# Kernel tuning notes

Hardware: AMD Instinct MI355X
Metric: run time of the kernel (lower is better)

The kernel has to match this reference:

```python
"""Hybrid streaming encoder trunk: one inference step for two request groups sharing weights.

Each of DEPTH layers:
  xn = RMSNorm(x)
  z  = xn @ W_in   (single combined projection; columns partitioned into
       [u_A | v_A | B | C | h | gate_A | gate_B])
  Mixer A (gMLP spatial gating, 128-position chunks, GMLP_GROUPS head groups):
       u, v = GELU(u_A), LayerNorm(GELU(v_A));  a = u * (tril(W_s[g]) v + b_s[g])
  Mixer B (short gated convolution): bconv = B * causal_depthwise_conv3(C * h)
  merge: m = sigmoid(gate_A) * (a @ W_pA) + sigmoid(gate_B) * (bconv @ W_pB)
  x = x + m @ W_o
  x = x + SwiGLU(RMSNorm(x))
Final RMSNorm.

Inputs:
  x_prompt   (BATCH, SEQ, D_MODEL)         first SEQ frames of new streams (positions 0..SEQ-1)
  x_sample   (DEC_BATCH, DEC_SEQ, D_MODEL) next frames of running streams (positions PAST_LEN..)
  state_conv (DEPTH, DEC_BATCH, CONV_WIDTH-1, WIDTH_B)  last 2 conv-input rows (C*h) per layer
  weights (see setup_inputs)
Outputs (tuple):
  y_prompt          (BATCH, SEQ, D_MODEL)
  y_sample          (DEC_BATCH, DEC_SEQ, D_MODEL)
  new_conv_prompt   (DEPTH, BATCH, CONV_WIDTH-1, WIDTH_B)       conv state left by the prompt group
  new_conv_sample   (DEPTH, DEC_BATCH, CONV_WIDTH-1, WIDTH_B)   updated conv state of the sample group
  new_gmlp_v_sample (DEPTH, DEC_BATCH, DEC_SEQ, WIDTH_A)        v rows of the new (partial) gMLP chunk
"""
import jax, jax.numpy as jnp
from jax import lax
import numpy as np

D_MODEL = 1024
BATCH = 32
SEQ = 2048
DEPTH = 4
DEC_BATCH = 32
DEC_SEQ = 32

GMLP_CHUNK = 128
GMLP_GROUPS = 8
WIDTH_A = D_MODEL
GMLP_HEAD = WIDTH_A // GMLP_GROUPS
WIDTH_B = D_MODEL
CONV_WIDTH = 3
D_FF = ((8 * D_MODEL // 3 + 255) // 256) * 256
EPS = 1e-6
SPLITS = (WIDTH_A, WIDTH_A, WIDTH_B, WIDTH_B, WIDTH_B, D_MODEL, D_MODEL)
IN_COLS = sum(SPLITS)
SPLIT_IDX = tuple(int(i) for i in np.cumsum(SPLITS)[:-1])


def rmsnorm(x, g):
    xf = x.astype(jnp.float32)
    r = lax.rsqrt(jnp.mean(xf * xf, axis=-1, keepdims=True) + EPS)
    return (xf * r).astype(x.dtype) * g


def layernorm(x, g, b):
    xf = x.astype(jnp.float32)
    mu = jnp.mean(xf, axis=-1, keepdims=True)
    var = jnp.mean(jnp.square(xf - mu), axis=-1, keepdims=True)
    return ((xf - mu) * lax.rsqrt(var + EPS)).astype(x.dtype) * g + b


def spatial_gate(v, w_s, b_s):
    """Causal per-group position mixing inside 128-position chunks.
    v: (B, L, WIDTH_A), chunks start at position 0 of v. w_s: (G, 128, 128), b_s: (G, 128)."""
    bsz, L, _ = v.shape
    n_chunks = -(-L // GMLP_CHUNK)
    pad = n_chunks * GMLP_CHUNK - L
    vp = jnp.pad(v, ((0, 0), (0, pad), (0, 0)))
    vr = vp.reshape(bsz, n_chunks, GMLP_CHUNK, GMLP_GROUPS, GMLP_HEAD)
    mask = jnp.tril(jnp.ones((GMLP_CHUNK, GMLP_CHUNK), dtype=bool))
    ws = jnp.where(mask[None], w_s, jnp.zeros_like(w_s))
    out = jnp.einsum('gij,bcjgd->bcigd', ws, vr) + b_s.T[None, None, :, :, None]
    return out.reshape(bsz, n_chunks * GMLP_CHUNK, WIDTH_A)[:, :L]


def mixer(xn, conv_prev, w_in, ln_g, ln_b, w_s, b_s, conv_w, w_pa, w_pb, w_o):
    """xn: (B, L, D); conv_prev: (B, 2, WIDTH_B). Returns (out, new conv rows, v rows)."""
    z = xn @ w_in
    u_a, v_a, bg, cg, hh, ga, gb = jnp.split(z, SPLIT_IDX, axis=-1)
    u = jax.nn.gelu(u_a, approximate=False)
    v = layernorm(jax.nn.gelu(v_a, approximate=False), ln_g, ln_b)
    a = u * spatial_gate(v, w_s, b_s)
    L = xn.shape[1]
    xc = jnp.concatenate([conv_prev, cg * hh], axis=1)
    conv = conv_w[0] * xc[:, :L] + conv_w[1] * xc[:, 1:L + 1] + conv_w[2] * xc[:, 2:]
    bconv = bg * conv
    m = jax.nn.sigmoid(ga) * (a @ w_pa) + jax.nn.sigmoid(gb) * (bconv @ w_pb)
    return m @ w_o, xc[:, -(CONV_WIDTH - 1):], v


def swiglu(x, w_gate, w_up, w_down):
    return (jax.nn.silu(x @ w_gate) * (x @ w_up)) @ w_down


def trunk(x, conv_states, norm_mix, w_in, ln_g, ln_b, w_s, b_s, conv_w,
          w_pa, w_pb, w_o, norm_ffn, w_gate, w_up, w_down, norm_final):
    new_conv, new_v = [], []
    for l in range(DEPTH):
        mo, c_new, v_rows = mixer(rmsnorm(x, norm_mix[l]), conv_states[l], w_in[l], ln_g[l], ln_b[l],
                                  w_s[l], b_s[l], conv_w[l], w_pa[l], w_pb[l], w_o[l])
        x = x + mo
        x = x + swiglu(rmsnorm(x, norm_ffn[l]), w_gate[l], w_up[l], w_down[l])
        new_conv.append(c_new)
        new_v.append(v_rows)
    return rmsnorm(x, norm_final), jnp.stack(new_conv), jnp.stack(new_v)


def setup_inputs(seed: int = 0) -> dict:
    key = jax.random.key(seed)
    ks = jax.random.split(key, 20)
    f32 = jnp.float32
    def nrm(k, shape, scale):
        return jax.random.normal(k, shape, f32) * scale
    return {
        "x_prompt": nrm(ks[0], (BATCH, SEQ, D_MODEL), 1.0),
        "x_sample": nrm(ks[1], (DEC_BATCH, DEC_SEQ, D_MODEL), 1.0),
        "state_conv": nrm(ks[2], (DEPTH, DEC_BATCH, CONV_WIDTH - 1, WIDTH_B), 1.0),
        "norm_mix": 1.0 + nrm(ks[3], (DEPTH, D_MODEL), 0.02),
        "w_in": nrm(ks[4], (DEPTH, D_MODEL, IN_COLS), D_MODEL ** -0.5),
        "gmlp_ln_g": 1.0 + nrm(ks[5], (DEPTH, WIDTH_A), 0.02),
        "gmlp_ln_b": nrm(ks[6], (DEPTH, WIDTH_A), 0.02),
        "w_s": nrm(ks[7], (DEPTH, GMLP_GROUPS, GMLP_CHUNK, GMLP_CHUNK), GMLP_CHUNK ** -0.5),
        "b_s": 1.0 + nrm(ks[8], (DEPTH, GMLP_GROUPS, GMLP_CHUNK), 0.02),
        "conv_w": nrm(ks[9], (DEPTH, CONV_WIDTH, WIDTH_B), CONV_WIDTH ** -0.5),
        "w_pa": nrm(ks[10], (DEPTH, WIDTH_A, D_MODEL), WIDTH_A ** -0.5),
        "w_pb": nrm(ks[11], (DEPTH, WIDTH_B, D_MODEL), WIDTH_B ** -0.5),
        "w_o": nrm(ks[12], (DEPTH, D_MODEL, D_MODEL), 0.5 * D_MODEL ** -0.5),
        "norm_ffn": 1.0 + nrm(ks[13], (DEPTH, D_MODEL), 0.02),
        "w_gate": nrm(ks[14], (DEPTH, D_MODEL, D_FF), D_MODEL ** -0.5),
        "w_up": nrm(ks[15], (DEPTH, D_MODEL, D_FF), D_MODEL ** -0.5),
        "w_down": nrm(ks[16], (DEPTH, D_FF, D_MODEL), 0.5 * D_FF ** -0.5),
        "norm_final": 1.0 + nrm(ks[17], (D_MODEL,), 0.02),
    }


def reference(x_prompt, x_sample, state_conv, norm_mix, w_in, gmlp_ln_g, gmlp_ln_b, w_s, b_s,
              conv_w, w_pa, w_pb, w_o, norm_ffn, w_gate, w_up, w_down, norm_final):
    params = (norm_mix, w_in, gmlp_ln_g, gmlp_ln_b, w_s, b_s, conv_w,
              w_pa, w_pb, w_o, norm_ffn, w_gate, w_up, w_down, norm_final)
    zero_conv = jnp.zeros((DEPTH, x_prompt.shape[0], CONV_WIDTH - 1, WIDTH_B), dtype=x_prompt.dtype)
    y_prompt, new_conv_prompt, _ = trunk(x_prompt, zero_conv, *params)
    y_sample, new_conv_sample, new_gmlp_v_sample = trunk(x_sample, state_conv, *params)
    return (y_prompt, y_sample, new_conv_prompt, new_conv_sample, new_gmlp_v_sample)
```

## Files before the change

### kernel.hip

```cpp
#include <hip/hip_runtime.h>
#include <hip/hip_cooperative_groups.h>
#include <cstdio>
#include <cstdint>
namespace cg = cooperative_groups;

#ifndef PHASE_MASK
#define PHASE_MASK 511
#endif
#ifndef PROBE_DUP
#define PROBE_DUP 0
#endif
#ifndef MK_MULTI
#define MK_MULTI 0
#endif

constexpr int MP = 65536, MS = 1024, MT = MP + MS, DM = 1024, NL = 4, DFF = 2816, NIN = 7168;
constexpr float EPS = 1e-6f;
constexpr size_t OUT_YS = (size_t)MP * DM, OUT_NCP = OUT_YS + (size_t)MS * DM, OUT_NCS = OUT_NCP + (size_t)NL * 32 * 2 * DM, OUT_V = OUT_NCS + (size_t)NL * 32 * 2 * DM;
constexpr size_t OUT_TOTAL = OUT_V + (size_t)NL * 32 * 32 * DM;

constexpr size_t MiB = (size_t)1 << 20;
constexpr size_t WS_SSQM = 0, WS_SSQF = 5 * MiB, WS_LNS = 10 * MiB;
constexpr size_t WS_CTL = 20 * MiB, CTL_BYTES = 16384;
constexpr size_t WS_W = 24 * MiB;
// ... 25 lines not shown

struct StaticOrder {
    int nM, nN, nwg, G, c, ntot;
    __host__ __device__ void init(int M, int N, int G_, int c_) { nM = MP / BM; nN = N / BM; nwg = nM * nN; G = G_; c = c_; ntot = nwg + 2 * ((M / BM) - nM) * nN; }
    __host__ __device__ bool next(int i, Unit& u) const {
        const long L = (long)i * G + c; if (L >= ntot) return false;
        if (L >= nwg) { const int h = (int)L - nwg, hp = h / nN; u.pn = h - hp * nN; u.pm = nM + (hp >> 1); u.half = 1; u.rbase = u.pm * BM + (hp & 1) * HALF; return true; }
        int wgid = (int)L; { const int q = nwg / NXCD, r = nwg % NXCD, xcd = wgid % NXCD, off = wgid / NXCD; wgid = (xcd < r ? xcd * (q + 1) : r * (q + 1) + (xcd - r) * q) + off; }
        const int nig = WGM * nN, gid = wgid / nig, fm = gid * WGM, gsz = (nM - fm) < WGM ? (nM - fm) : WGM;
        u.pm = fm + ((wgid % nig) % gsz); u.pn = (wgid % nig) / gsz; u.half = 0; u.rbase = u.pm * BM; return true;
    }
    __device__ __forceinline__ void a_ready(const Unit&) const {}
    __device__ __forceinline__ void done(const Unit&) const {}
};

__device__ __forceinline__ unsigned cvt_pk_bf16(float lo, float hi) { unsigned r; asm volatile("v_cvt_pk_bf16_f32 %0, %1, %2" : "=v"(r) : "v"(lo), "v"(hi)); return r; }
__device__ __forceinline__ float bf_lo(unsigned w) { return __uint_as_float(w << 16); }
__device__ __forceinline__ float bf_hi(unsigned w) { return __uint_as_float(w & 0xffff0000u); }
__device__ __forceinline__ f32x2 gelu_pk(f32x2 v) {
    const f32x2 av = __builtin_elementwise_abs(v), d = av * 0.2316418882f + 1.0f;
    f32x2 t; t.x = __builtin_amdgcn_rcpf(d.x); t.y = __builtin_amdgcn_rcpf(d.y);
    f32x2 q = t * 0.5307027145f + (-0.7265760135f); q = q * t + 0.7107068705f; q = q * t + (-0.142248368f); q = q * t + 0.127414796f; q = q * t;
    const f32x2 s = (v * v) * (-0.72134752044f);
    f32x2 e; e.x = __builtin_amdgcn_exp2f(s.x); e.y = __builtin_amdgcn_exp2f(s.y);
    const f32x2 m = v * (q * e), r = v - m;
    f32x2 o; o.x = v.x < 0.f ? m.x : r.x; o.y = v.y < 0.f ? m.y : r.y; return o;
}
__device__ __forceinline__ f32x4 gelu4(f32x4 v) { const f32x2 a = gelu_pk((f32x2){v[0], v[1]}), b = gelu_pk((f32x2){v[2], v[3]}); return (f32x4){a.x, a.y, b.x, b.y}; }
__device__ __forceinline__ float sigmoidf_(float x) { return __builtin_amdgcn_rcpf(1.0f + __builtin_amdgcn_exp2f(x * -1.44269504f)); }
__device__ __forceinline__ f32x4 sigmoid4(f32x4 v) { return (f32x4){sigmoidf_(v[0]), sigmoidf_(v[1]), sigmoidf_(v[2]), sigmoidf_(v[3])}; }
// ... 15 lines not shown
}
__device__ __forceinline__ f32x4 unpk_lo(u32x4 w) { return (f32x4){bf_lo(w[0]), bf_hi(w[0]), bf_lo(w[1]), bf_hi(w[1])}; }
__device__ __forceinline__ f32x4 unpk_hi(u32x4 w) { return (f32x4){bf_lo(w[2]), bf_hi(w[2]), bf_lo(w[3]), bf_hi(w[3])}; }

struct EpiA {
    static constexpr bool PERM = true, AFTER_DRAIN = false; static constexpr int NVM = 16;

    bf16_t* AB; bf16_t* GV; bf16_t* CH; const float* ssq; float* lns;
    __device__ __forceinline__ void operator()(const f32x4 (&acc)[2][2][4][2], const Unit& u, int wr, int wc, int fr, int fq) const {
        const int row0 = u.rbase + wr * 64 + fr, cw = wc * 32 + 8 * fq, pn = u.pn;
        float rsv[2][4]; wave_rstd(ssq, u.rbase + wr * 64, fr + 16 * fq, fr, rsv);
        if (pn < 4) {
#pragma unroll
            for (int ai = 0; ai < 2; ++ai)
#pragma unroll
                for (int m = 0; m < 4; ++m) { if (ai == 1 && u.half) continue; const int row = row0 + ai * HALF + m * 16; const float rs = rsv[ai][m]; bf16_t* rowp = AB + (size_t)row * 2048 + pn * 256 + cw;
#pragma unroll
                    for (int bj = 0; bj < 2; ++bj) *(u32x4*)(rowp + bj * HALF) = pack8(gelu4(acc[ai][bj][m][0] * rs), gelu4(acc[ai][bj][m][1] * rs)); }
        } else if (pn < 8) {
#pragma unroll
            for (int ai = 0; ai < 2; ++ai)
#pragma unroll
                for (int m = 0; m < 4; ++m) { if (ai == 1 && u.half) continue; const int row = row0 + ai * HALF + m * 16; const float rs = rsv[ai][m]; bf16_t* rowp = GV + (size_t)row * 1024 + (pn - 4) * 256 + cw;
                    float s = 0.f, q = 0.f;
#pragma unroll
                    for (int bj = 0; bj < 2; ++bj) { const u32x4 w = pack8(gelu4(acc[ai][bj][m][0] * rs), gelu4(acc[ai][bj][m][1] * rs)); *(u32x4*)(rowp + bj * HALF) = w;
#pragma unroll
                        for (int e = 0; e < 4; ++e) { const float a = bf_lo(w[e]), b = bf_hi(w[e]); s += a + b; q += a * a + b * b; } }
                    s += __shfl_xor(s, 16); s += __shfl_xor(s, 32); q += __shfl_xor(q, 16); q += __shfl_xor(q, 32);
                    if (fq == 0) *(f32x2*)(lns + ((size_t)row * 16 + (pn - 4) * 4 + wc) * 2) = (f32x2){s, q}; }
        } else if (pn < 12) {
#pragma unroll
            for (int ai = 0; ai < 2; ++ai)
#pragma unroll
                for (int m = 0; m < 4; ++m) { if (ai == 1 && u.half) continue; const int row = row0 + ai * HALF + m * 16; const float rs = rsv[ai][m]; bf16_t* rowp = AB + (size_t)row * 2048 + 1024 + (pn - 8) * 256 + cw;
#pragma unroll
                    for (int bj = 0; bj < 2; ++bj) *(u32x4*)(rowp + bj * HALF) = pack8(acc[ai][bj][m][0] * rs, acc[ai][bj][m][1] * rs); }
        } else {
#pragma unroll
            for (int ai = 0; ai < 2; ++ai)
#pragma unroll
                for (int m = 0; m < 4; ++m) { if (ai == 1 && u.half) continue; const int row = row0 + ai * HALF + m * 16; const float rs = rsv[ai][m]; const float rs2 = rs * rs;
                    *(u32x4*)(CH + (size_t)row * 1024 + (pn - 12) * 128 + cw) = pack8(acc[ai][0][m][0] * acc[ai][1][m][0] * rs2, acc[ai][0][m][1] * acc[ai][1][m][1] * rs2); }
        }
    }
};
struct EpiC {
    static constexpr bool PERM = true, AFTER_DRAIN = false; static constexpr int NVM = 16;

    bf16_t* T;
    __device__ __forceinline__ void operator()(const f32x4 (&acc)[2][2][4][2], const Unit& u, int wr, int wc, int fr, int fq) const {
        const int row0 = u.rbase + wr * 64 + fr, cw = u.pn * 256 + wc * 32 + 8 * fq;
// ... 15 lines not shown
#pragma unroll
        for (int m = 0; m < 4; ++m) { const bf16_t* tp = T + (size_t)(row0 + m * 16) * 2048 + cw; tt[m][0] = *(const u32x4*)tp; tt[m][1] = *(const u32x4*)(tp + 1024); }
        float rsv[2][4]; wave_rstd(ssq, u.rbase + wr * 64, fr + 16 * fq, fr, rsv);
#pragma unroll
        for (int ai = 0; ai < 2; ++ai) {
            if (ai == 1 && u.half) break;
            if (ai == 1) {
#pragma unroll
                for (int m = 0; m < 4; ++m) { const bf16_t* tp = T + (size_t)(row0 + HALF + m * 16) * 2048 + cw; tt[m][0] = *(const u32x4*)tp; tt[m][1] = *(const u32x4*)(tp + 1024); } }
#pragma unroll
            for (int m = 0; m < 4; ++m) { const int row = row0 + ai * HALF + m * 16; const float rs = rsv[ai][m];
                const u32x4 t1 = tt[m][0], t2 = tt[m][1];
                const f32x4 a0 = sigmoid4(acc[ai][0][m][0] * rs), a1 = sigmoid4(acc[ai][0][m][1] * rs), b0 = sigmoid4(acc[ai][1][m][0] * rs), b1 = sigmoid4(acc[ai][1][m][1] * rs);
                const f32x4 p0 = {bf_lo(t1[0]), bf_hi(t1[0]), bf_lo(t1[1]), bf_hi(t1[1])}, p1 = {bf_lo(t1[2]), bf_hi(t1[2]), bf_lo(t1[3]), bf_hi(t1[3])};
                const f32x4 q0 = {bf_lo(t2[0]), bf_hi(t2[0]), bf_lo(t2[1]), bf_hi(t2[1])}, q1 = {bf_lo(t2[2]), bf_hi(t2[2]), bf_lo(t2[3]), bf_hi(t2[3])};
                *(u32x4*)(MM + (size_t)row * 1024 + cw) = pack8(a0 * p0 + b0 * q0, a1 * p1 + b1 * q1); }
            asm volatile("" ::: "memory");
        }
    }
};
struct EpiRes {
    static constexpr bool PERM = true, AFTER_DRAIN = false; static constexpr int NVM = 24;

    bf16_t* xb; float* ssq;
    __device__ __forceinline__ void operator()(const f32x4 (&acc)[2][2][4][2], const Unit& u, int wr, int wc, int fr, int fq) const {
        const int row0 = u.rbase + wr * 64 + fr, cw = u.pn * BM + wc * 32 + 8 * fq;
#pragma unroll
        for (int ai = 0; ai < 2; ++ai) {
            if (ai == 1 && u.half) break;
            u32x4 xo[4][2];
#pragma unroll
            for (int m = 0; m < 4; ++m)
#pragma unroll
                for (int bj = 0; bj < 2; ++bj) xo[m][bj] = *(const u32x4*)(xb + (size_t)(row0 + ai * HALF + m * 16) * DM + cw + bj * HALF);
#pragma unroll
            for (int m = 0; m < 4; ++m) { const int row = row0 + ai * HALF + m * 16; float q = 0.f;
#pragma unroll
                for (int bj = 0; bj < 2; ++bj) { const u32x4 w = pack8(acc[ai][bj][m][0] + unpk_lo(xo[m][bj]), acc[ai][bj][m][1] + unpk_hi(xo[m][bj]));
                    *(u32x4*)(xb + (size_t)row * DM + cw + bj * HALF) = w;
#pragma unroll
                    for (int e = 0; e < 4; ++e) { const float a = bf_lo(w[e]), b = bf_hi(w[e]); q += a * a + b * b; } }
                q += __shfl_xor(q, 16); q += __shfl_xor(q, 32);
                if (fq == 0) ssq[(size_t)row * 16 + u.pn * 4 + wc] = q; }
            asm volatile("" ::: "memory");
        }
    }
};
struct EpiF {
    static constexpr bool PERM = true, AFTER_DRAIN = false; static constexpr int NVM = 16;

    bf16_t* H; const float* ssq;
    __device__ __forceinline__ void operator()(const f32x4 (&acc)[2][2][4][2], const Unit& u, int wr, int wc, int fr, int fq) const {
        const int row0 = u.rbase + wr * 64 + fr, cw = u.pn * 128 + wc * 32 + 8 * fq;
        float rsv[2][4]; wave_rstd(ssq, u.rbase + wr * 64, fr + 16 * fq, fr, rsv);
#pragma unroll
        for (int ai = 0; ai < 2; ++ai)
#pragma unroll
            for (int m = 0; m < 4; ++m) { if (ai == 1 && u.half) continue; const int row = row0 + ai * HALF + m * 16; const float rs = rsv[ai][m];
                const f32x4 g0 = acc[ai][0][m][0] * rs, g1 = acc[ai][0][m][1] * rs, u0 = acc[ai][1][m][0] * rs, u1 = acc[ai][1][m][1] * rs;
                *(u32x4*)(H + (size_t)row * DFF + cw) = pack8(g0 * sigmoid4(g0) * u0, g1 * sigmoid4(g1) * u1); }
    }
};

#ifndef PG8_SP2
#define PG8_SP2 true
#endif
#ifndef PG8_ALIGN
#define PG8_ALIGN true
#endif
template <class Epi, class Sched, bool SP2 = PG8_SP2, bool ALIGN_EPI = PG8_ALIGN>
__device__ __forceinline__ void gemm_phase(PG8_LAS unsigned char* lds, const Gemm g, const Sched& S, const Epi& E) {
    int tid = threadIdx.x; asm volatile("" : "+v"(tid));
    const int wid = __builtin_amdgcn_readfirstlane(tid >> 6), lane = tid & 63, wr = wid >> 2, wc = wid & 3, fr = lane & 15, fq = lane >> 4;
    const int K = g.K, nt = K / BK, lda = g.lda;
    unsigned voffA[2], voffB[2];
#pragma unroll
    for (int i = 0; i < 2; ++i) { int R, C; stage_rc(tid * 16 + i * 8192, R, C); const int Rb = Epi::PERM ? ((R & ~31) + perm32(R & 31)) : R;
        voffA[i] = (unsigned)(R * lda + C) * 2u; voffB[i] = (unsigned)(Rb * K + C) * 2u; }
    const size_t kstep = (size_t)(BK * 2);
    const size_t hstepA = (size_t)HALF * lda * 2, hstepB = (size_t)HALF * K * 2;
    const size_t tstepA = 2 * hstepA, tstepB = 2 * hstepB;
    const unsigned ldsw = (unsigned)wid * 1024u;
    const int aoff = lds_byte(wr * 64 + fr, fq * 8), boff = lds_byte(wc * 32 + fr, fq * 8);
#define PG8_SA(b, h) (((b) * 2 + (h)) * HTB)
#define PG8_SB(b, h) ((4 + (b) * 2 + (h)) * HTB)
#define PG8_STAGE(bufoff, gbase, voff) do { _Pragma("unroll") for (int _i = 0; _i < 2; ++_i) \
        __builtin_amdgcn_global_load_lds((const unsigned*)((const char*)(gbase) + (voff)[_i]), (PG8_LAS unsigned*)(lds + (bufoff) + ldsw + _i * 8192), 16, 0, 0); } while (0)
#define PG8_LDA(dst, b, h) do { _Pragma("unroll") for (int m = 0; m < 4; ++m) _Pragma("unroll") for (int k = 0; k < 2; ++k) dst[m][k] = *(const PG8_LAS bf16x8*)(lds + PG8_SA(b, h) + aoff + m * 2048 + k * 1024); } while (0)
#define PG8_LDB(dst, b, h) do { _Pragma("unroll") for (int n = 0; n < 2; ++n) _Pragma("unroll") for (int k = 0; k < 2; ++k) dst[n][k] = *(const PG8_LAS bf16x8*)(lds + PG8_SB(b, h) + boff + n * 2048 + k * 1024); } while (0)
#define PG8_MMA(ai, bj, At, Bt) do { __builtin_amdgcn_s_setprio(1); _Pragma("unroll") for (int m = 0; m < 4; ++m) _Pragma("unroll") for (int n = 0; n < 2; ++n) _Pragma("unroll") for (int k = 0; k < 2; ++k) \
        acc[ai][bj][m][n] = __builtin_amdgcn_mfma_f32_16x16x32_bf16(Bt[n][k], At[m][k], acc[ai][bj][m][n], 0, 0, 0); __builtin_amdgcn_s_setprio(0); } while (0)
#define PG8_WAIT_V(n) asm volatile("s_waitcnt vmcnt(" #n ")" ::: "memory")
#define PG8_WAIT_L(n) asm volatile("s_waitcnt lgkmcnt(" #n ")" ::: "memory")
#define PG8_WAIT_V8X do { if constexpr (Epi::NVM >= 24) asm volatile("s_cmp_eq_u32 %0, 0\n\ts_cbranch_scc1 1f\n\ts_waitcnt vmcnt(8)\n1:\n\ts_waitcnt vmcnt(32)" :: "s"(t) : "scc", "memory"); \
        else asm volatile("s_cmp_eq_u32 %0, 0\n\ts_cbranch_scc1 1f\n\ts_waitcnt vmcnt(8)\n1:\n\ts_waitcnt vmcnt(24)" :: "s"(t) : "scc", "memory"); } while (0)
#define PG8_BAR __builtin_amdgcn_s_barrier()
#define PG8_SCHED __builtin_amdgcn_sched_barrier(0)
#define PG8_APTR(u) ((const char*)g.A + (size_t)((u).rbase) * lda * 2 + (((u).pn >= g.asplit_pn) ? (size_t)g.asplit_off * 2 : (size_t)0))
    Unit cur, nxt; int ui = 0;
    if (!S.next(0, cur)) return;
    f32x4 acc[2][2][4][2];
#pragma unroll
    for (int a = 0; a < 2; ++a)
#pragma unroll
        for (int b = 0; b < 2; ++b)
#pragma unroll
            for (int m = 0; m < 4; ++m)
#pragma unroll
                for (int n = 0; n < 2; ++n) acc[a][b][m][n] = (f32x4){0.f, 0.f, 0.f, 0.f};
    bf16x8 At[4][2], B0[2][2], B1[2][2];
    const char* cA = PG8_APTR(cur); const char* cB = (const char*)g.Bt + (size_t)cur.pn * tstepB;
    S.a_ready(cur);
    if constexpr (SP2) {
// ... 79 lines not shown
}
}

using pg8::bf16_t; using pg8::f32x4; using pg8::u32x4; using pg8::u32x2; using pg8::bf16x8;
using pg8::cvt_pk_bf16; using pg8::bf_lo; using pg8::bf_hi;

struct Params {
    const float* x_prompt; const float* x_sample; const float* state_conv; const float* norm_mix; const float* w_in; const float* ln_g; const float* ln_b;
    const float* w_s; const float* b_s; const float* conv_w; const float* w_pa; const float* w_pb; const float* w_o; const float* norm_ffn;
    const float* w_gate; const float* w_up; const float* w_down; const float* norm_final;
    float* out; unsigned char* ws; int ph_lo, ph_hi;
};
constexpr int LDS_BYTES = pg8::STAGE_BYTES + 256;
constexpr int NPHASE = 2 + 7 * NL;

__device__ __forceinline__ void transpose_tile(const float* __restrict__ src, int ld, int k0, int col0, const float* __restrict__ scale, bf16_t* __restrict__ dst, int K, float* t, int tid) {
    const int r = tid >> 4, c4 = tid & 15;
#pragma unroll
    for (int pass = 0; pass < 2; ++pass) { const int k = r + 32 * pass; const f32x4 v = *(const f32x4*)(src + (size_t)(k0 + k) * ld + col0 + 4 * c4); const float s = scale ? scale[k0 + k] : 1.0f;
        t[k * 65 + 4 * c4 + 0] = v[0] * s; t[k * 65 + 4 * c4 + 1] = v[1] * s; t[k * 65 + 4 * c4 + 2] = v[2] * s; t[k * 65 + 4 * c4 + 3] = v[3] * s; }
    __syncthreads();
    const int n = tid >> 3, kc = tid & 7; u32x4 w;
    w.x = cvt_pk_bf16(t[(8 * kc + 0) * 65 + n], t[(8 * kc + 1) * 65 + n]); w.y = cvt_pk_bf16(t[(8 * kc + 2) * 65 + n], t[(8 * kc + 3) * 65 + n]);
    w.z = cvt_pk_bf16(t[(8 * kc + 4) * 65 + n], t[(8 * kc + 5) * 65 + n]); w.w = cvt_pk_bf16(t[(8 * kc + 6) * 65 + n], t[(8 * kc + 7) * 65 + n]);
    *(u32x4*)(dst + (size_t)n * K + k0 + 8 * kc) = w;
    __syncthreads();
}
constexpr int IT_WIN = (NIN / 64) * 16, IT_WPAB = 32 * 16, IT_WO = 16 * 16, IT_WGU = (2 * DFF / 64) * 16, IT_WD = 16 * (DFF / 64), IT_LAYER = IT_WIN + IT_WPAB + IT_WO + IT_WGU + IT_WD;

__device__ __forceinline__ void p0_prologue(const Params& p, float* ldsf, int layer, int first, bool misc) {
    unsigned char* ws = p.ws;
    float* ssqm = (float*)(ws + WS_SSQM);
    int tid = threadIdx.x; asm volatile("" : "+v"(tid));
    const int G = gridDim.x, b = blockIdx.x;
    for (int it = b - first; it >= 0 && it < IT_LAYER; it += G - first) {
        const int l = layer; int r = it; unsigned char* lw = ws + WS_W + (size_t)l * LW_BYTES;
        if (r < IT_WIN) { const int ntile = r >> 4, kt = r & 15, n0 = ntile * 64; int col;
            if (n0 < 3072) col = n0; else if (n0 < 5120) { const int t = n0 - 3072; col = ((t & 128) ? 4096 : 3072) + (t >> 8) * 128 + (t & 127); } else { const int t = n0 - 5120; col = ((t & 128) ? 6144 : 5120) + (t >> 8) * 128 + (t & 127); }
            transpose_tile(p.w_in + (size_t)l * DM * NIN, NIN, kt * 64, col, p.norm_mix + l * DM, (bf16_t*)(lw + LW_WIN) + (size_t)n0 * DM, DM, ldsf, tid); continue; }
        r -= IT_WIN;
        if (r < IT_WPAB) { const int ntile = r >> 4, kt = r & 15, n0 = ntile * 64;
            const float* src = (n0 < 1024) ? p.w_pa + (size_t)l * DM * DM : p.w_pb + (size_t)l * DM * DM;
            transpose_tile(src, DM, kt * 64, n0 & 1023, nullptr, (bf16_t*)(lw + LW_WPAB) + (size_t)n0 * DM, DM, ldsf, tid); continue; }
        r -= IT_WPAB;
        if (r < IT_WO) { const int ntile = r >> 4, kt = r & 15, n0 = ntile * 64;
            transpose_tile(p.w_o + (size_t)l * DM * DM, DM, kt * 64, n0, nullptr, (bf16_t*)(lw + LW_WO) + (size_t)n0 * DM, DM, ldsf, tid); continue; }
        r -= IT_WO;
        if (r < IT_WGU) { const int ntile = r >> 4, kt = r & 15, n0 = ntile * 64;
            const float* src = ((n0 & 128) ? p.w_up : p.w_gate) + (size_t)l * DM * DFF; const int col = (n0 >> 8) * 128 + (n0 & 127);
            transpose_tile(src, DFF, kt * 64, col, p.norm_ffn + l * DM, (bf16_t*)(lw + LW_WGU) + (size_t)n0 * DM, DM, ldsf, tid); continue; }
        r -= IT_WGU;
        { const int ntile = r / (DFF / 64), kt = r % (DFF / 64), n0 = ntile * 64;
            transpose_tile(p.w_down + (size_t)l * DFF * DM, DM, kt * 64, n0, nullptr, (bf16_t*)(lw + LW_WD) + (size_t)n0 * DFF, DFF, ldsf, tid); }
    }
    if (!misc) return;
    for (int i = b * 512 + tid; i < NL * 8 * 128 * 128; i += G * 512) {
        const int l = i >> 17, rem = i & 131071, ii = (rem >> 7) & 127, jj = rem & 127;
        const float* wsrc = p.w_s + (size_t)(i - rem);
        const int grp = rem >> 14;
        unsigned char* lw = ws + WS_W + (size_t)l * LW_BYTES;
        const float vp = (jj <= ii) ? p.w_s[i] : 0.f;
        const float vs = ((ii >> 5) == (jj >> 5) && (jj & 31) <= (ii & 31)) ? wsrc[grp * 16384 + (ii & 31) * 128 + (jj & 31)] : 0.f;
        ((bf16_t*)(lw + LW_WSP))[rem] = (bf16_t)(cvt_pk_bf16(vp, 0.f) & 0xffffu);
        ((bf16_t*)(lw + LW_WSS))[rem] = (bf16_t)(cvt_pk_bf16(vs, 0.f) & 0xffffu);
    }
    { const int wave = tid >> 6, lane = tid & 63; bf16_t* xb = (bf16_t*)(ws + WS_XB);
      for (int row = b * 8 + wave; row < MT; row += 2 * G * 8) {
          const int row2 = row + G * 8; const bool has2 = row2 < MT;
          const float* xr = (row < MP) ? p.x_prompt + (size_t)row * DM : p.x_sample + (size_t)(row - MP) * DM;
          const float* xr2 = has2 ? ((row2 < MP) ? p.x_prompt + (size_t)row2 * DM : p.x_sample + (size_t)(row2 - MP) * DM) : xr;
          f32x4 v[4], v2[4];
#pragma unroll
          for (int j = 0; j < 4; ++j) { v[j] = *(const f32x4*)(xr + 4 * (lane + 64 * j)); v2[j] = *(const f32x4*)(xr2 + 4 * (lane + 64 * j)); }
          float q = 0.f, q2 = 0.f;
#pragma unroll
          for (int j = 0; j < 4; ++j) { q += (v[j][0] * v[j][0] + v[j][1] * v[j][1]) + (v[j][2] * v[j][2] + v[j][3] * v[j][3]); q2 += (v2[j][0] * v2[j][0] + v2[j][1] * v2[j][1]) + (v2[j][2] * v2[j][2] + v2[j][3] * v2[j][3]);
              u32x2 w; w.x = cvt_pk_bf16(v[j][0], v[j][1]); w.y = cvt_pk_bf16(v[j][2], v[j][3]); *(u32x2*)(xb + (size_t)row * DM + 4 * (lane + 64 * j)) = w;
              if (has2) { u32x2 w2; w2.x = cvt_pk_bf16(v2[j][0], v2[j][1]); w2.y = cvt_pk_bf16(v2[j][2], v2[j][3]); *(u32x2*)(xb + (size_t)row2 * DM + 4 * (lane + 64 * j)) = w2; } }
#pragma unroll
          for (int o = 32; o >= 1; o >>= 1) { q += __shfl_xor(q, o); q2 += __shfl_xor(q2, o); }
          if (lane < 4) { ((f32x4*)(ssqm + (size_t)row * 16))[lane] = (f32x4){lane == 0 ? q : 0.f, 0.f, 0.f, 0.f};
              if (has2) ((f32x4*)(ssqm + (size_t)row2 * 16))[lane] = (f32x4){lane == 0 ? q2 : 0.f, 0.f, 0.f, 0.f}; }
      } }
}

constexpr int VT_PITCH = 136;
__device__ __forceinline__ void gate_conv_phase(const Params& p, int l, unsigned char* lds) {
    unsigned char* ws = p.ws;
    const float* lns = (const float*)(ws + WS_LNS);
    bf16_t* AB = (bf16_t*)(ws + WS_AB); const bf16_t* GV = (const bf16_t*)(ws + WS_GV); const bf16_t* CH = (const bf16_t*)(ws + WS_CH);
    const unsigned char* lw = ws + WS_W + (size_t)l * LW_BYTES;
    bf16_t* vT = (bf16_t*)lds;
    float* mr = (float*)(lds + 128 * VT_PITCH * 2);
// ... 5 lines not shown
    const int total = (MT / 128) * 8;
    int item = blockIdx.x; if (item >= total) return;
    const int g = item & 7, c0 = g * 128, irow = 16 * w + fr;
    const bf16_t* WsP = (const bf16_t*)(lw + LW_WSP) + g * 16384 + irow * 128 + 8 * fq;
    bf16x8 wf[4];
#pragma unroll
    for (int ks = 0; ks < 4; ++ks) wf[ks] = *(const bf16x8*)(WsP + 32 * ks);
    float bs = p.b_s[(l * 8 + g) * 128 + irow];
    const float* cwp = p.conv_w + (size_t)l * 3 * DM + c0 + 8 * ci;
    bool was_smp = false;
    f32x4 sl0, sl1; u32x2 gv[8]; u32x4 uu[4];
#define GC_LOAD(it) do { const int r0_ = ((it) >> 3) * 128; \
        const f32x4* sl_ = (const f32x4*)(lns + (size_t)(r0_ + (tid >> 2)) * 32 + (tid & 3) * 8); sl0 = sl_[0]; sl1 = sl_[1]; \
        _Pragma("unroll") for (int jj = 0; jj < 8; ++jj) gv[jj] = *(const u32x2*)(GV + (size_t)(r0_ + 8 * jg + jj) * DM + c0 + 4 * cq); } while (0)
#define GC_LOADU(it) do { const int r0_ = ((it) >> 3) * 128; \
        _Pragma("unroll") for (int pp = 0; pp < 4; ++pp) uu[pp] = *(const u32x4*)(AB + (size_t)(r0_ + irow) * 2048 + c0 + 8 * fq + 32 * pp); } while (0)
    GC_LOAD(item); GC_LOADU(item);
    for (;;) {
        const int ct = item >> 3, row0 = ct * 128; const bool smp = ct >= MP / 128;
        if (smp && !was_smp) {
            const bf16_t* WsS = (const bf16_t*)(lw + LW_WSS) + g * 16384 + irow * 128 + 8 * fq;
#pragma unroll
            for (int ks = 0; ks < 4; ++ks) wf[ks] = *(const bf16x8*)(WsS + 32 * ks);
            bs = p.b_s[(l * 8 + g) * 128 + (irow & 31)]; was_smp = true; }
        bf16_t* rowp = AB + (size_t)(row0 + irow) * 2048 + c0 + 8 * fq;
        const f32x4 lg = *(const f32x4*)(p.ln_g + l * DM + c0 + 4 * cq), lb = *(const f32x4*)(p.ln_b + l * DM + c0 + 4 * cq);
        { float sm = (sl0[0] + sl0[2]) + (sl1[0] + sl1[2]), sq = (sl0[1] + sl0[3]) + (sl1[1] + sl1[3]);
          sm += __shfl_xor(sm, 1); sq += __shfl_xor(sq, 1); sm += __shfl_xor(sm, 2); sq += __shfl_xor(sq, 2);
          if ((tid & 3) == 0) { const float mean = sm * (1.0f / 1024.0f), var = sq * (1.0f / 1024.0f) - mean * mean; mr[2 * (tid >> 2)] = mean; mr[2 * (tid >> 2) + 1] = __builtin_amdgcn_rsqf(fmaxf(var, 0.f) + EPS); } }
        __syncthreads();
        { float v[8][4];
#pragma unroll
          for (int jj = 0; jj < 8; ++jj) { const float mean = mr[2 * (8 * jg + jj)], rstd = mr[2 * (8 * jg + jj) + 1];
              v[jj][0] = (bf_lo(gv[jj].x) - mean) * rstd * lg[0] + lb[0]; v[jj][1] = (bf_hi(gv[jj].x) - mean) * rstd * lg[1] + lb[1];
              v[jj][2] = (bf_lo(gv[jj].y) - mean) * rstd * lg[2] + lb[2]; v[jj][3] = (bf_hi(gv[jj].y) - mean) * rstd * lg[3] + lb[3];
              if (smp) *(f32x4*)(p.out + OUT_V + ((size_t)l * MS + (row0 + 8 * jg + jj - MP)) * DM + c0 + 4 * cq) = (f32x4){v[jj][0], v[jj][1], v[jj][2], v[jj][3]}; }
#pragma unroll
          for (int e = 0; e < 4; ++e) { u32x4 wv; wv.x = cvt_pk_bf16(v[0][e], v[1][e]); wv.y = cvt_pk_bf16(v[2][e], v[3][e]); wv.z = cvt_pk_bf16(v[4][e], v[5][e]); wv.w = cvt_pk_bf16(v[6][e], v[7][e]);
              *(u32x4*)(vT + (4 * cq + e) * VT_PITCH + 8 * jg) = wv; } }
        u32x4 ch0[4], ch1[4], ch2[4], bg[4];
#pragma unroll
        for (int vv = 0; vv < 4; ++vv) { const int i = (tid >> 4) + 32 * vv, row = row0 + i, c = c0 + 8 * ci; const int pos = smp ? ((row - MP) & 31) : (row & 2047);
            const u32x4 z4 = {0u, 0u, 0u, 0u};
            ch0[vv] = *(const u32x4*)(CH + (size_t)row * DM + c);
            ch1[vv] = (pos >= 1) ? *(const u32x4*)(CH + (size_t)(row - 1) * DM + c) : z4;
            ch2[vv] = (pos >= 2) ? *(const u32x4*)(CH + (size_t)(row - 2) * DM + c) : z4;
            bg[vv] = *(const u32x4*)(AB + (size_t)row * 2048 + 1024 + c); }
        const int nitem = item + (int)gridDim.x; const bool has_next = nitem < total;
        if (has_next) GC_LOAD(nitem);
        __syncthreads();
        { f32x4 acc[8];
#pragma unroll
          for (int dt = 0; dt < 8; ++dt) acc[dt] = (f32x4){0.f, 0.f, 0.f, 0.f};
#pragma unroll
          for (int ks = 0; ks < 4; ++ks) if (ks < nks) {
#pragma unroll
              for (int dt = 0; dt < 8; ++dt) { const int d = 32 * (dt >> 1) + 8 * (fr >> 2) + 4 * (dt & 1) + (fr & 3);
                  const bf16x8 vf = *(const bf16x8*)(vT + d * VT_PITCH + 32 * ks + 8 * fq);
                  acc[dt] = __builtin_amdgcn_mfma_f32_16x16x32_bf16(vf, wf[ks], acc[dt], 0, 0, 0); } }
#pragma unroll
          for (int pp = 0; pp < 4; ++pp) { const f32x4 s0 = acc[2 * pp] + bs, s1 = acc[2 * pp + 1] + bs;
              const f32x4 u0 = {bf_lo(uu[pp][0]), bf_hi(uu[pp][0]), bf_lo(uu[pp][1]), bf_hi(uu[pp][1])}, u1 = {bf_lo(uu[pp][2]), bf_hi(uu[pp][2]), bf_lo(uu[pp][3]), bf_hi(uu[pp][3])};
              *(u32x4*)(rowp + 32 * pp) = pg8::pack8(u0 * s0, u1 * s1); } }
        if (has_next) GC_LOADU(nitem);
        const f32x4 w0a = *(const f32x4*)(cwp), w0b = *(const f32x4*)(cwp + 4), w1a = *(const f32x4*)(cwp + DM), w1b = *(const f32x4*)(cwp + DM + 4), w2a = *(const f32x4*)(cwp + 2 * DM), w2b = *(const f32x4*)(cwp + 2 * DM + 4);
#pragma unroll
        for (int vv = 0; vv < 4; ++vv) { const int i = (tid >> 4) + 32 * vv, row = row0 + i, c = c0 + 8 * ci; const int pos = smp ? ((row - MP) & 31) : (row & 2047);
            float f0[8], f1[8], f2[8], o[8];
#pragma unroll
            for (int e = 0; e < 4; ++e) { f0[2 * e] = bf_lo(ch0[vv][e]); f0[2 * e + 1] = bf_hi(ch0[vv][e]); f1[2 * e] = bf_lo(ch1[vv][e]); f1[2 * e + 1] = bf_hi(ch1[vv][e]); f2[2 * e] = bf_lo(ch2[vv][e]); f2[2 * e + 1] = bf_hi(ch2[vv][e]); }
            if (smp && pos < 2) { const int sq = (row - MP) >> 5; const float* stp = p.state_conv + ((size_t)(l * 32 + sq) * 2) * DM + c;
                if (pos == 0) { const f32x4 a = *(const f32x4*)(stp + DM), bq = *(const f32x4*)(stp + DM + 4); f1[0] = a[0]; f1[1] = a[1]; f1[2] = a[2]; f1[3] = a[3]; f1[4] = bq[0]; f1[5] = bq[1]; f1[6] = bq[2]; f1[7] = bq[3]; }
                { const float* s2 = stp + (pos == 0 ? 0 : DM); const f32x4 a = *(const f32x4*)(s2), bq = *(const f32x4*)(s2 + 4); f2[0] = a[0]; f2[1] = a[1]; f2[2] = a[2]; f2[3] = a[3]; f2[4] = bq[0]; f2[5] = bq[1]; f2[6] = bq[2]; f2[7] = bq[3]; } }
#pragma unroll
            for (int e = 0; e < 4; ++e) { o[e] = w0a[e] * f2[e] + w1a[e] * f1[e] + w2a[e] * f0[e]; o[4 + e] = w0b[e] * f2[4 + e] + w1b[e] * f1[4 + e] + w2b[e] * f0[4 + e]; }
            u32x4 ov;
#pragma unroll
            for (int e = 0; e < 4; ++e) ov[e] = cvt_pk_bf16(o[2 * e] * bf_lo(bg[vv][e]), o[2 * e + 1] * bf_hi(bg[vv][e]));
            *(u32x4*)(AB + (size_t)row * 2048 + 1024 + c) = ov;
            const int lastpos = smp ? 31 : 2047;
            if (pos >= lastpos - 1) { float* op = smp ? p.out + OUT_NCS + (((size_t)l * 32 + ((row - MP) >> 5)) * 2 + (pos - (lastpos - 1))) * DM + c
                                                      : p.out + OUT_NCP + (((size_t)l * 32 + (row >> 11)) * 2 + (pos - (lastpos - 1))) * DM + c;
                *(f32x4*)op = (f32x4){f0[0], f0[1], f0[2], f0[3]}; *(f32x4*)(op + 4) = (f32x4){f0[4], f0[5], f0[6], f0[7]}; } }
        __syncthreads();
        if (!has_next) break;
        item = nitem;
    }
#undef GC_LOAD
#undef GC_LOADU
}

__device__ __forceinline__ void final_norm_phase(const Params& p) {
    const float* __restrict__ ssq = (const float*)(p.ws + WS_SSQM); const bf16_t* __restrict__ xb = (const bf16_t*)(p.ws + WS_XB); float* __restrict__ out = p.out;
    const size_t n8 = (size_t)MT * DM / 8;
    int tid = threadIdx.x; asm volatile("" : "+v"(tid));
    const size_t stride = (size_t)gridDim.x * 512;
    const int c = (tid & 127) * 8;
    const f32x4 g0 = *(const f32x4*)(p.norm_final + c), g1 = *(const f32x4*)(p.norm_final + c + 4);
    for (size_t i = (size_t)blockIdx.x * 512 + tid; i < n8; i += 4 * stride) {
        u32x4 w[4]; f32x4 s0[4], s1[4], s2[4], s3[4];
#pragma unroll
        for (int k = 0; k < 4; ++k) { const size_t ii = i + k * stride; if (ii < n8) { w[k] = *(const u32x4*)(xb + ii * 8); const f32x4* s = (const f32x4*)(ssq + (ii >> 7) * 16); s0[k] = s[0]; s1[k] = s[1]; s2[k] = s[2]; s3[k] = s[3]; } }
#pragma unroll
        for (int k = 0; k < 4; ++k) { const size_t ii = i + k * stride; if (ii < n8) { const f32x4 t = (s0[k] + s1[k]) + (s2[k] + s3[k]);
            const float rs = __builtin_amdgcn_rsqf(((t[0] + t[1]) + (t[2] + t[3])) * (1.0f / 1024.0f) + EPS);
            ((f32x4*)out)[2 * ii] = pg8::unpk_lo(w[k]) * rs * g0; ((f32x4*)out)[2 * ii + 1] = pg8::unpk_hi(w[k]) * rs * g1; } }
    }
}

#define LAS __attribute__((address_space(3)))
#define XB_TMO      128
#define XB_XCNT(j)  (256  + 64 * (j))
#define XB_XSUB(j)  (1280 + 64 * (j))
#define XB_XGEN(j)  (2304 + 64 * (j))
#define XB_TOP      3328
#define XB_TOPGEN   3392
#define XCD_BAR_WORDS 3456
// ... 151 lines not shown
```

Before: 11.14 ms.

## Store activations and weight copies in 16x32 micro-tiled layout for GEMM loads

Switches the bf16 activation buffers (AB, MM, xb, H) and the transposed weight copies from row-major to a blocked 16-row by 32-column tile layout via a new mt_off helper. All GEMM epilogues, the gMLP/conv phases, the final norm and the weight-prep transpose now write and read through this mapping, and the GEMM staging offsets and k-step are changed to match. The goal is for each 512-element tile loaded into LDS to be one contiguous 1 KiB block, which should improve global-load coalescing and cut the number of DRAM pages touched. In exchange, the row-indexed phases (the gMLP phase reading GV and CH, the conv-state reads) now do scattered accesses or keep mixed layouts, and the 32-row permutation is now baked into the weight copies.

```diff
diff --git a/kernel.hip b/kernel.hip
--- a/kernel.hip
+++ b/kernel.hip
@@ -63,6 +63,7 @@
     __device__ __forceinline__ void done(const Unit&) const {}
 };
 
+__host__ __device__ __forceinline__ size_t mt_off(int row, int col, int ncols) { return ((size_t)((row >> 4) * (ncols >> 5) + (col >> 5)) << 9) + (size_t)(((row & 15) << 5) + (col & 31)); }
 __device__ __forceinline__ unsigned cvt_pk_bf16(float lo, float hi) { unsigned r; asm volatile("v_cvt_pk_bf16_f32 %0, %1, %2" : "=v"(r) : "v"(lo), "v"(hi)); return r; }
 __device__ __forceinline__ float bf_lo(unsigned w) { return __uint_as_float(w << 16); }
 __device__ __forceinline__ float bf_hi(unsigned w) { return __uint_as_float(w & 0xffff0000u); }
@@ -108,9 +109,9 @@
 #pragma unroll
             for (int ai = 0; ai < 2; ++ai)
 #pragma unroll
-                for (int m = 0; m < 4; ++m) { if (ai == 1 && u.half) continue; const int row = row0 + ai * HALF + m * 16; const float rs = rsv[ai][m]; bf16_t* rowp = AB + (size_t)row * 2048 + pn * 256 + cw;
-#pragma unroll
-                    for (int bj = 0; bj < 2; ++bj) *(u32x4*)(rowp + bj * HALF) = pack8(gelu4(acc[ai][bj][m][0] * rs), gelu4(acc[ai][bj][m][1] * rs)); }
+                for (int m = 0; m < 4; ++m) { if (ai == 1 && u.half) continue; const int row = row0 + ai * HALF + m * 16; const float rs = rsv[ai][m]; bf16_t* rowp = AB + mt_off(row, pn * 256 + cw, 2048);
+#pragma unroll
+                    for (int bj = 0; bj < 2; ++bj) *(u32x4*)(rowp + bj * 4 * 512) = pack8(gelu4(acc[ai][bj][m][0] * rs), gelu4(acc[ai][bj][m][1] * rs)); }
         } else if (pn < 8) {
 #pragma unroll
             for (int ai = 0; ai < 2; ++ai)
@@ -127,9 +128,9 @@
 #pragma unroll
             for (int ai = 0; ai < 2; ++ai)
 #pragma unroll
-                for (int m = 0; m < 4; ++m) { if (ai == 1 && u.half) continue; const int row = row0 + ai * HALF + m * 16; const float rs = rsv[ai][m]; bf16_t* rowp = AB + (size_t)row * 2048 + 1024 + (pn - 8) * 256 + cw;
-#pragma unroll
-                    for (int bj = 0; bj < 2; ++bj) *(u32x4*)(rowp + bj * HALF) = pack8(acc[ai][bj][m][0] * rs, acc[ai][bj][m][1] * rs); }
+                for (int m = 0; m < 4; ++m) { if (ai == 1 && u.half) continue; const int row = row0 + ai * HALF + m * 16; const float rs = rsv[ai][m]; bf16_t* rowp = AB + mt_off(row, 1024 + (pn - 8) * 256 + cw, 2048);
+#pragma unroll
+                    for (int bj = 0; bj < 2; ++bj) *(u32x4*)(rowp + bj * 4 * 512) = pack8(acc[ai][bj][m][0] * rs, acc[ai][bj][m][1] * rs); }
         } else {
 #pragma unroll
             for (int ai = 0; ai < 2; ++ai)
@@ -175,7 +176,7 @@
                 const f32x4 a0 = sigmoid4(acc[ai][0][m][0] * rs), a1 = sigmoid4(acc[ai][0][m][1] * rs), b0 = sigmoid4(acc[ai][1][m][0] * rs), b1 = sigmoid4(acc[ai][1][m][1] * rs);
                 const f32x4 p0 = {bf_lo(t1[0]), bf_hi(t1[0]), bf_lo(t1[1]), bf_hi(t1[1])}, p1 = {bf_lo(t1[2]), bf_hi(t1[2]), bf_lo(t1[3]), bf_hi(t1[3])};
                 const f32x4 q0 = {bf_lo(t2[0]), bf_hi(t2[0]), bf_lo(t2[1]), bf_hi(t2[1])}, q1 = {bf_lo(t2[2]), bf_hi(t2[2]), bf_lo(t2[3]), bf_hi(t2[3])};
-                *(u32x4*)(MM + (size_t)row * 1024 + cw) = pack8(a0 * p0 + b0 * q0, a1 * p1 + b1 * q1); }
+                *(u32x4*)(MM + mt_off(row, cw, 1024)) = pack8(a0 * p0 + b0 * q0, a1 * p1 + b1 * q1); }
             asm volatile("" ::: "memory");
         }
     }
@@ -193,12 +194,12 @@
 #pragma unroll
             for (int m = 0; m < 4; ++m)
 #pragma unroll
-                for (int bj = 0; bj < 2; ++bj) xo[m][bj] = *(const u32x4*)(xb + (size_t)(row0 + ai * HALF + m * 16) * DM + cw + bj * HALF);
+                for (int bj = 0; bj < 2; ++bj) xo[m][bj] = *(const u32x4*)(xb + mt_off(row0 + ai * HALF + m * 16, cw + bj * HALF, DM));
 #pragma unroll
             for (int m = 0; m < 4; ++m) { const int row = row0 + ai * HALF + m * 16; float q = 0.f;
 #pragma unroll
                 for (int bj = 0; bj < 2; ++bj) { const u32x4 w = pack8(acc[ai][bj][m][0] + unpk_lo(xo[m][bj]), acc[ai][bj][m][1] + unpk_hi(xo[m][bj]));
-                    *(u32x4*)(xb + (size_t)row * DM + cw + bj * HALF) = w;
+                    *(u32x4*)(xb + mt_off(row, cw + bj * HALF, DM)) = w;
 #pragma unroll
                     for (int e = 0; e < 4; ++e) { const float a = bf_lo(w[e]), b = bf_hi(w[e]); q += a * a + b * b; } }
                 q += __shfl_xor(q, 16); q += __shfl_xor(q, 32);
@@ -219,7 +220,7 @@
 #pragma unroll
             for (int m = 0; m < 4; ++m) { if (ai == 1 && u.half) continue; const int row = row0 + ai * HALF + m * 16; const float rs = rsv[ai][m];
                 const f32x4 g0 = acc[ai][0][m][0] * rs, g1 = acc[ai][0][m][1] * rs, u0 = acc[ai][1][m][0] * rs, u1 = acc[ai][1][m][1] * rs;
-                *(u32x4*)(H + (size_t)row * DFF + cw) = pack8(g0 * sigmoid4(g0) * u0, g1 * sigmoid4(g1) * u1); }
+                *(u32x4*)(H + mt_off(row, cw, DFF)) = pack8(g0 * sigmoid4(g0) * u0, g1 * sigmoid4(g1) * u1); }
     }
 };
 
@@ -237,8 +238,9 @@
     unsigned voffA[2], voffB[2];
 #pragma unroll
     for (int i = 0; i < 2; ++i) { int R, C; stage_rc(tid * 16 + i * 8192, R, C); const int Rb = Epi::PERM ? ((R & ~31) + perm32(R & 31)) : R;
-        voffA[i] = (unsigned)(R * lda + C) * 2u; voffB[i] = (unsigned)(Rb * K + C) * 2u; }
-    const size_t kstep = (size_t)(BK * 2);
+        (void)Rb; static_assert(Epi::PERM, "the weight copies are stored with the 32-row permutation baked in");
+        voffA[i] = (unsigned)mt_off(R, C, lda) * 2u; voffB[i] = (unsigned)mt_off(R, C, K) * 2u; }
+    const size_t kstep = (size_t)2048;
     const size_t hstepA = (size_t)HALF * lda * 2, hstepB = (size_t)HALF * K * 2;
     const size_t tstepA = 2 * hstepA, tstepB = 2 * hstepB;
     const unsigned ldsw = (unsigned)wid * 1024u;
@@ -257,7 +259,7 @@
         else asm volatile("s_cmp_eq_u32 %0, 0\n\ts_cbranch_scc1 1f\n\ts_waitcnt vmcnt(8)\n1:\n\ts_waitcnt vmcnt(24)" :: "s"(t) : "scc", "memory"); } while (0)
 #define PG8_BAR __builtin_amdgcn_s_barrier()
 #define PG8_SCHED __builtin_amdgcn_sched_barrier(0)
-#define PG8_APTR(u) ((const char*)g.A + (size_t)((u).rbase) * lda * 2 + (((u).pn >= g.asplit_pn) ? (size_t)g.asplit_off * 2 : (size_t)0))
+#define PG8_APTR(u) ((const char*)g.A + (size_t)((u).rbase) * lda * 2 + (((u).pn >= g.asplit_pn) ? (size_t)g.asplit_off * 32 : (size_t)0))
     Unit cur, nxt; int ui = 0;
     if (!S.next(0, cur)) return;
     f32x4 acc[2][2][4][2];
@@ -367,7 +369,7 @@
 constexpr int LDS_BYTES = pg8::STAGE_BYTES + 256;
 constexpr int NPHASE = 2 + 7 * NL;
 
-__device__ __forceinline__ void transpose_tile(const float* __restrict__ src, int ld, int k0, int col0, const float* __restrict__ scale, bf16_t* __restrict__ dst, int K, float* t, int tid) {
+__device__ __forceinline__ void transpose_tile(const float* __restrict__ src, int ld, int k0, int col0, const float* __restrict__ scale, bf16_t* __restrict__ dstbase, int n0, int K, float* t, int tid) {
     const int r = tid >> 4, c4 = tid & 15;
 #pragma unroll
     for (int pass = 0; pass < 2; ++pass) { const int k = r + 32 * pass; const f32x4 v = *(const f32x4*)(src + (size_t)(k0 + k) * ld + col0 + 4 * c4); const float s = scale ? scale[k0 + k] : 1.0f;
@@ -376,7 +378,8 @@
     const int n = tid >> 3, kc = tid & 7; u32x4 w;
     w.x = cvt_pk_bf16(t[(8 * kc + 0) * 65 + n], t[(8 * kc + 1) * 65 + n]); w.y = cvt_pk_bf16(t[(8 * kc + 2) * 65 + n], t[(8 * kc + 3) * 65 + n]);
     w.z = cvt_pk_bf16(t[(8 * kc + 4) * 65 + n], t[(8 * kc + 5) * 65 + n]); w.w = cvt_pk_bf16(t[(8 * kc + 6) * 65 + n], t[(8 * kc + 7) * 65 + n]);
-    *(u32x4*)(dst + (size_t)n * K + k0 + 8 * kc) = w;
+    const int nl = n0 + n, c5 = nl & 31, rho = 16 * ((c5 >> 2) & 1) + (((c5 >> 3) << 2) | (c5 & 3)), P = (nl & ~31) + rho;
+    *(u32x4*)(dstbase + pg8::mt_off(P, k0 + 8 * kc, K)) = w;
     __syncthreads();
 }
 constexpr int IT_WIN = (NIN / 64) * 16, IT_WPAB = 32 * 16, IT_WO = 16 * 16, IT_WGU = (2 * DFF / 64) * 16, IT_WD = 16 * (DFF / 64), IT_LAYER = IT_WIN + IT_WPAB + IT_WO + IT_WGU + IT_WD;
@@ -390,21 +393,21 @@
         const int l = layer; int r = it; unsigned char* lw = ws + WS_W + (size_t)l * LW_BYTES;
         if (r < IT_WIN) { const int ntile = r >> 4, kt = r & 15, n0 = ntile * 64; int col;
             if (n0 < 3072) col = n0; else if (n0 < 5120) { const int t = n0 - 3072; col = ((t & 128) ? 4096 : 3072) + (t >> 8) * 128 + (t & 127); } else { const int t = n0 - 5120; col = ((t & 128) ? 6144 : 5120) + (t >> 8) * 128 + (t & 127); }
-            transpose_tile(p.w_in + (size_t)l * DM * NIN, NIN, kt * 64, col, p.norm_mix + l * DM, (bf16_t*)(lw + LW_WIN) + (size_t)n0 * DM, DM, ldsf, tid); continue; }
+            transpose_tile(p.w_in + (size_t)l * DM * NIN, NIN, kt * 64, col, p.norm_mix + l * DM, (bf16_t*)(lw + LW_WIN), n0, DM, ldsf, tid); continue; }
         r -= IT_WIN;
         if (r < IT_WPAB) { const int ntile = r >> 4, kt = r & 15, n0 = ntile * 64;
             const float* src = (n0 < 1024) ? p.w_pa + (size_t)l * DM * DM : p.w_pb + (size_t)l * DM * DM;
-            transpose_tile(src, DM, kt * 64, n0 & 1023, nullptr, (bf16_t*)(lw + LW_WPAB) + (size_t)n0 * DM, DM, ldsf, tid); continue; }
+            transpose_tile(src, DM, kt * 64, n0 & 1023, nullptr, (bf16_t*)(lw + LW_WPAB), n0, DM, ldsf, tid); continue; }
         r -= IT_WPAB;
         if (r < IT_WO) { const int ntile = r >> 4, kt = r & 15, n0 = ntile * 64;
-            transpose_tile(p.w_o + (size_t)l * DM * DM, DM, kt * 64, n0, nullptr, (bf16_t*)(lw + LW_WO) + (size_t)n0 * DM, DM, ldsf, tid); continue; }
+            transpose_tile(p.w_o + (size_t)l * DM * DM, DM, kt * 64, n0, nullptr, (bf16_t*)(lw + LW_WO), n0, DM, ldsf, tid); continue; }
         r -= IT_WO;
         if (r < IT_WGU) { const int ntile = r >> 4, kt = r & 15, n0 = ntile * 64;
             const float* src = ((n0 & 128) ? p.w_up : p.w_gate) + (size_t)l * DM * DFF; const int col = (n0 >> 8) * 128 + (n0 & 127);
-            transpose_tile(src, DFF, kt * 64, col, p.norm_ffn + l * DM, (bf16_t*)(lw + LW_WGU) + (size_t)n0 * DM, DM, ldsf, tid); continue; }
+            transpose_tile(src, DFF, kt * 64, col, p.norm_ffn + l * DM, (bf16_t*)(lw + LW_WGU), n0, DM, ldsf, tid); continue; }
         r -= IT_WGU;
         { const int ntile = r / (DFF / 64), kt = r % (DFF / 64), n0 = ntile * 64;
-            transpose_tile(p.w_down + (size_t)l * DFF * DM, DM, kt * 64, n0, nullptr, (bf16_t*)(lw + LW_WD) + (size_t)n0 * DFF, DFF, ldsf, tid); }
+            transpose_tile(p.w_down + (size_t)l * DFF * DM, DM, kt * 64, n0, nullptr, (bf16_t*)(lw + LW_WD), n0, DFF, ldsf, tid); }
     }
     if (!misc) return;
     for (int i = b * 512 + tid; i < NL * 8 * 128 * 128; i += G * 512) {
@@ -428,8 +431,8 @@
           float q = 0.f, q2 = 0.f;
 #pragma unroll
           for (int j = 0; j < 4; ++j) { q += (v[j][0] * v[j][0] + v[j][1] * v[j][1]) + (v[j][2] * v[j][2] + v[j][3] * v[j][3]); q2 += (v2[j][0] * v2[j][0] + v2[j][1] * v2[j][1]) + (v2[j][2] * v2[j][2] + v2[j][3] * v2[j][3]);
-              u32x2 w; w.x = cvt_pk_bf16(v[j][0], v[j][1]); w.y = cvt_pk_bf16(v[j][2], v[j][3]); *(u32x2*)(xb + (size_t)row * DM + 4 * (lane + 64 * j)) = w;
-              if (has2) { u32x2 w2; w2.x = cvt_pk_bf16(v2[j][0], v2[j][1]); w2.y = cvt_pk_bf16(v2[j][2], v2[j][3]); *(u32x2*)(xb + (size_t)row2 * DM + 4 * (lane + 64 * j)) = w2; } }
+              u32x2 w; w.x = cvt_pk_bf16(v[j][0], v[j][1]); w.y = cvt_pk_bf16(v[j][2], v[j][3]); *(u32x2*)(xb + pg8::mt_off(row, 4 * (lane + 64 * j), DM)) = w;
+              if (has2) { u32x2 w2; w2.x = cvt_pk_bf16(v2[j][0], v2[j][1]); w2.y = cvt_pk_bf16(v2[j][2], v2[j][3]); *(u32x2*)(xb + pg8::mt_off(row2, 4 * (lane + 64 * j), DM)) = w2; } }
 #pragma unroll
           for (int o = 32; o >= 1; o >>= 1) { q += __shfl_xor(q, o); q2 += __shfl_xor(q2, o); }
           if (lane < 4) { ((f32x4*)(ssqm + (size_t)row * 16))[lane] = (f32x4){lane == 0 ? q : 0.f, 0.f, 0.f, 0.f};
@@ -465,7 +468,7 @@
         const f32x4* sl_ = (const f32x4*)(lns + (size_t)(r0_ + (tid >> 2)) * 32 + (tid & 3) * 8); sl0 = sl_[0]; sl1 = sl_[1]; \
         _Pragma("unroll") for (int jj = 0; jj < 8; ++jj) gv[jj] = *(const u32x2*)(GV + (size_t)(r0_ + 8 * jg + jj) * DM + c0 + 4 * cq); } while (0)
 #define GC_LOADU(it) do { const int r0_ = ((it) >> 3) * 128; \
-        _Pragma("unroll") for (int pp = 0; pp < 4; ++pp) uu[pp] = *(const u32x4*)(AB + (size_t)(r0_ + irow) * 2048 + c0 + 8 * fq + 32 * pp); } while (0)
+        _Pragma("unroll") for (int pp = 0; pp < 4; ++pp) uu[pp] = *(const u32x4*)(AB + pg8::mt_off(r0_ + irow, c0 + 8 * fq, 2048) + 512 * pp); } while (0)
     GC_LOAD(item); GC_LOADU(item);
     for (;;) {
         const int ct = item >> 3, row0 = ct * 128; const bool smp = ct >= MP / 128;
@@ -474,7 +477,7 @@
 #pragma unroll
             for (int ks = 0; ks < 4; ++ks) wf[ks] = *(const bf16x8*)(WsS + 32 * ks);
             bs = p.b_s[(l * 8 + g) * 128 + (irow & 31)]; was_smp = true; }
-        bf16_t* rowp = AB + (size_t)(row0 + irow) * 2048 + c0 + 8 * fq;
+        bf16_t* rowp = AB + pg8::mt_off(row0 + irow, c0 + 8 * fq, 2048);
         const f32x4 lg = *(const f32x4*)(p.ln_g + l * DM + c0 + 4 * cq), lb = *(const f32x4*)(p.ln_b + l * DM + c0 + 4 * cq);
         { float sm = (sl0[0] + sl0[2]) + (sl1[0] + sl1[2]), sq = (sl0[1] + sl0[3]) + (sl1[1] + sl1[3]);
           sm += __shfl_xor(sm, 1); sq += __shfl_xor(sq, 1); sm += __shfl_xor(sm, 2); sq += __shfl_xor(sq, 2);
@@ -496,7 +499,7 @@
             ch0[vv] = *(const u32x4*)(CH + (size_t)row * DM + c);
             ch1[vv] = (pos >= 1) ? *(const u32x4*)(CH + (size_t)(row - 1) * DM + c) : z4;
             ch2[vv] = (pos >= 2) ? *(const u32x4*)(CH + (size_t)(row - 2) * DM + c) : z4;
-            bg[vv] = *(const u32x4*)(AB + (size_t)row * 2048 + 1024 + c); }
+            bg[vv] = *(const u32x4*)(AB + pg8::mt_off(row, 1024 + c, 2048)); }
         const int nitem = item + (int)gridDim.x; const bool has_next = nitem < total;
         if (has_next) GC_LOAD(nitem);
         __syncthreads();
@@ -512,7 +515,7 @@
 #pragma unroll
           for (int pp = 0; pp < 4; ++pp) { const f32x4 s0 = acc[2 * pp] + bs, s1 = acc[2 * pp + 1] + bs;
               const f32x4 u0 = {bf_lo(uu[pp][0]), bf_hi(uu[pp][0]), bf_lo(uu[pp][1]), bf_hi(uu[pp][1])}, u1 = {bf_lo(uu[pp][2]), bf_hi(uu[pp][2]), bf_lo(uu[pp][3]), bf_hi(uu[pp][3])};
-              *(u32x4*)(rowp + 32 * pp) = pg8::pack8(u0 * s0, u1 * s1); } }
+              *(u32x4*)(rowp + 512 * pp) = pg8::pack8(u0 * s0, u1 * s1); } }
         if (has_next) GC_LOADU(nitem);
         const f32x4 w0a = *(const f32x4*)(cwp), w0b = *(const f32x4*)(cwp + 4), w1a = *(const f32x4*)(cwp + DM), w1b = *(const f32x4*)(cwp + DM + 4), w2a = *(const f32x4*)(cwp + 2 * DM), w2b = *(const f32x4*)(cwp + 2 * DM + 4);
 #pragma unroll
@@ -528,7 +531,7 @@
             u32x4 ov;
 #pragma unroll
             for (int e = 0; e < 4; ++e) ov[e] = cvt_pk_bf16(o[2 * e] * bf_lo(bg[vv][e]), o[2 * e + 1] * bf_hi(bg[vv][e]));
-            *(u32x4*)(AB + (size_t)row * 2048 + 1024 + c) = ov;
+            *(u32x4*)(AB + pg8::mt_off(row, 1024 + c, 2048)) = ov;
             const int lastpos = smp ? 31 : 2047;
             if (pos >= lastpos - 1) { float* op = smp ? p.out + OUT_NCS + (((size_t)l * 32 + ((row - MP) >> 5)) * 2 + (pos - (lastpos - 1))) * DM + c
                                                       : p.out + OUT_NCP + (((size_t)l * 32 + (row >> 11)) * 2 + (pos - (lastpos - 1))) * DM + c;
@@ -551,7 +554,7 @@
     for (size_t i = (size_t)blockIdx.x * 512 + tid; i < n8; i += 4 * stride) {
         u32x4 w[4]; f32x4 s0[4], s1[4], s2[4], s3[4];
 #pragma unroll
-        for (int k = 0; k < 4; ++k) { const size_t ii = i + k * stride; if (ii < n8) { w[k] = *(const u32x4*)(xb + ii * 8); const f32x4* s = (const f32x4*)(ssq + (ii >> 7) * 16); s0[k] = s[0]; s1[k] = s[1]; s2[k] = s[2]; s3[k] = s[3]; } }
+        for (int k = 0; k < 4; ++k) { const size_t ii = i + k * stride; if (ii < n8) { w[k] = *(const u32x4*)(xb + pg8::mt_off((int)(ii >> 7), c, DM)); const f32x4* s = (const f32x4*)(ssq + (ii >> 7) * 16); s0[k] = s[0]; s1[k] = s[1]; s2[k] = s[2]; s3[k] = s[3]; } }
 #pragma unroll
         for (int k = 0; k < 4; ++k) { const size_t ii = i + k * stride; if (ii < n8) { const f32x4 t = (s0[k] + s1[k]) + (s2[k] + s3[k]);
             const float rs = __builtin_amdgcn_rsqf(((t[0] + t[1]) + (t[2] + t[3])) * (1.0f / 1024.0f) + EPS);
```

Result: no change. 10.92 ms (-1.9%).
